# Optimization experiments

Hardware: AMD Instinct MI355X
Metric: run time of the kernel (lower is better)

The kernel has to match this reference:

```python
import jax, jax.numpy as jnp
from jax import lax
import numpy as np


D_MODEL = 1024
BATCH = 8
SEQ = 4096
DEPTH = 2

CTX_LEN = 256
GRID_W = 64
BLOCK = 128
WINDOW = 128
ROPE_BASE = 10000.0
EPS = 1e-6
N_MOD = 6
D_FF = 4 * D_MODEL

A_HEADS = 4
A_HEAD_DIM = D_MODEL // 8
A_WIDTH = A_HEADS * A_HEAD_DIM
A_GATES = 4 * A_HEADS
B_HEADS = 8
B_KV_HEADS = 2
B_HEAD_DIM = D_MODEL // 16
B_WIDTH = B_HEADS * B_HEAD_DIM
B_KV_WIDTH = B_KV_HEADS * B_HEAD_DIM
AB_IN = 4 * A_WIDTH + A_GATES + B_WIDTH + 2 * B_KV_WIDTH
AB_OUT = A_WIDTH + B_WIDTH
C_HEADS = 8
C_KV_HEADS = 2
C_HEAD_DIM = D_MODEL // 8
C_WIDTH = C_HEADS * C_HEAD_DIM
C_KV_WIDTH = C_KV_HEADS * C_HEAD_DIM
C_IN = C_WIDTH + 2 * C_KV_WIDTH


def rms_norm(x, g):
    xf = x.astype(jnp.float32)
    y = xf * lax.rsqrt(jnp.mean(xf * xf, axis=-1, keepdims=True) + EPS)
    return (y * g.astype(jnp.float32)).astype(x.dtype)


def modulate(x, g, mod, i):
    return rms_norm(x, g) * (1 + mod[:, :, i + 1]) + mod[:, :, i]


def sq_relu_mlp(h, w1, w2):
    return jnp.square(jax.nn.relu(h @ w1)) @ w2


def axial_rope_tables(n_tokens, head_dim):
    rows = n_tokens // GRID_W
    row = jnp.broadcast_to(jnp.arange(rows)[:, None], (rows, GRID_W)).reshape(n_tokens).astype(jnp.float32)
    col = jnp.broadcast_to(jnp.arange(GRID_W)[None, :], (rows, GRID_W)).reshape(n_tokens).astype(jnp.float32)
    pairs_per_axis = head_dim // 4
    inv_freq = ROPE_BASE ** (-jnp.arange(pairs_per_axis, dtype=jnp.float32) / pairs_per_axis)
    ang = jnp.concatenate([row[:, None] * inv_freq, col[:, None] * inv_freq], axis=-1)
    return jnp.cos(ang), jnp.sin(ang)


def apply_rope(x, cos, sin):
    half = x.shape[-1] // 2
    xf = x.astype(jnp.float32)
    x1, x2 = xf[..., :half], xf[..., half:]
    cs, sn = cos[:, None, :], sin[:, None, :]
    return jnp.concatenate([x1 * cs - x2 * sn, x2 * cs + x1 * sn], axis=-1).astype(x.dtype)


def gqa_attend(q, k, v, sink=None):
    b, tq, hq, d = q.shape
    hkv = k.shape[2]
    g = hq // hkv
    s = jnp.einsum('bqhgd,bkhd->bhgqk', q.reshape(b, tq, hkv, g, d), k).astype(jnp.float32) * d ** -0.5
    if sink is None:
        p = jax.nn.softmax(s, axis=-1)
    else:
        s_sink = jnp.broadcast_to(sink.astype(jnp.float32).reshape(1, hkv, g, 1, 1), s.shape[:-1] + (1,))
        p = jax.nn.softmax(jnp.concatenate([s, s_sink], axis=-1), axis=-1)[..., :-1]
    o = jnp.einsum('bhgqk,bkhd->bqhgd', p.astype(v.dtype), v)
    return o.reshape(b, tq, hq * d)


def banded_window_attention(q, k, v, k_ctx, v_ctx, sink):
    b, t, hq, d = q.shape
    hkv = k.shape[2]
    g = hq // hkv
    nb = t // BLOCK
    n_ctx = k_ctx.shape[1]
    nw = 3 * BLOCK
    scale = d ** -0.5
    qb = jnp.moveaxis(q.reshape(b, nb, BLOCK, hkv, g, d), 1, 0)

    def band(a):
        a = jnp.pad(a, ((0, 0), (BLOCK, BLOCK), (0, 0), (0, 0))).reshape(b, nb + 2, BLOCK, hkv, d)
        a = jnp.concatenate([a[:, :-2], a[:, 1:-1], a[:, 2:]], axis=2)
        return jnp.moveaxis(a, 1, 0)

    kw, vw = band(k), band(v)
    qpos = jnp.arange(nb)[:, None, None] * BLOCK + jnp.arange(BLOCK)[None, :, None]
    kpos = (jnp.arange(nb)[:, None, None] - 1) * BLOCK + jnp.arange(nw)[None, None, :]
    valid = (jnp.abs(kpos - qpos) <= WINDOW) & (kpos >= 0) & (kpos < t)
    sink_l = sink.astype(jnp.float32).reshape(1, hkv, g, 1, 1)

    def one_block(args):
        qn, kn, vn, valid_n = args
        s_win = jnp.einsum('bqhgd,bkhd->bhgqk', qn, kn).astype(jnp.float32) * scale
        s_win = jnp.where(valid_n, s_win, -jnp.inf)
        s_ctx = jnp.einsum('bqhgd,bchd->bhgqc', qn, k_ctx).astype(jnp.float32) * scale
        s_sink = jnp.broadcast_to(sink_l, s_win.shape[:-1] + (1,))
        p = jax.nn.softmax(jnp.concatenate([s_win, s_ctx, s_sink], axis=-1), axis=-1).astype(v.dtype)
        o = (jnp.einsum('bhgqk,bkhd->bqhgd', p[..., :nw], vn)
             + jnp.einsum('bhgqc,bchd->bqhgd', p[..., nw:nw + n_ctx], v_ctx))
        return o.reshape(b, BLOCK, hq * d)

    o = lax.map(one_block, (qb, kw, vw, valid))
    return jnp.moveaxis(o, 0, 1).reshape(b, t, hq * d)


def mlstm_dir(q, k, v, log_i, log_f, state):
    n_chunks = q.shape[2] // BLOCK

    def to_chunks(a):
        a = a.reshape(a.shape[:2] + (n_chunks, BLOCK) + a.shape[3:])
        return jnp.moveaxis(a, 2, 0)

    lower = jnp.tril(jnp.ones((BLOCK, BLOCK), dtype=bool))

    def step(carry, inp):
        c_mat, n_vec, m = carry
        qc, kc, vc, ic, fc = inp
        bcum = jnp.cumsum(fc, axis=-1)
        d_log = jnp.where(lower, bcum[..., :, None] - bcum[..., None, :] + ic[..., None, :], -jnp.inf)
        inter_log = bcum + m[..., None]
        m_t = jnp.maximum(inter_log, jnp.max(d_log, axis=-1))
        inter_w = jnp.exp(inter_log - m_t)
        s = jnp.einsum('bhtd,bhsd->bhts', qc, kc) * jnp.exp(d_log - m_t[..., None])
        num = inter_w[..., None] * jnp.einsum('bhtd,bhde->bhte', qc, c_mat) + jnp.einsum('bhts,bhse->bhte', s, vc)
        den = inter_w * jnp.einsum('bhtd,bhd->bht', qc, n_vec) + jnp.sum(s, axis=-1)
        h = num / jnp.maximum(jnp.abs(den), jnp.exp(-m_t))[..., None]
        b_last = bcum[..., -1]
        w_log = b_last[..., None] - bcum + ic
        m_new = jnp.maximum(b_last + m, jnp.max(w_log, axis=-1))
        carry_w = jnp.exp(b_last + m - m_new)
        w = jnp.exp(w_log - m_new[..., None])
        c_new = carry_w[..., None, None] * c_mat + jnp.einsum('bhs,bhsd,bhse->bhde', w, kc, vc)
        n_new = carry_w[..., None] * n_vec + jnp.einsum('bhs,bhsd->bhd', w, kc)
        return (c_new, n_new, m_new), h

    state, h = lax.scan(step, state, (to_chunks(q), to_chunks(k), to_chunks(v), to_chunks(log_i), to_chunks(log_f)))
    h = jnp.moveaxis(h, 0, 2)
    return h.reshape(h.shape[:2] + (-1, h.shape[-1])), state


def mlstm_bidir(q, k, v, gates, state_f, state_b):
    li_f, lf_f, li_b, lf_b = gates
    h_f, st_f = mlstm_dir(q, k, v, li_f, lf_f, state_f)
    flip = lambda a: jnp.flip(a, axis=2)
    h_b, st_b = mlstm_dir(flip(q), flip(k), flip(v), flip(li_b), flip(lf_b), state_b)
    return h_f + flip(h_b), st_f, st_b


def ab_mixer(h_ctx, h_lat, w_in, gate_b, a_norm_g, q_norm_g, k_norm_g, sink, w_out, need_ctx):
    batch = h_lat.shape[0]
    sizes = [A_WIDTH] * 4 + [A_GATES, B_WIDTH, B_KV_WIDTH]
    bounds = [int(s) for s in np.cumsum(sizes)]

    def project(h):
        t = h.shape[1]
        qa, ka, va, oa, ga, qb, kb, vb = jnp.split(h @ w_in, bounds, axis=-1)
        heads_a = lambda a: a.reshape(batch, t, A_HEADS, A_HEAD_DIM).transpose(0, 2, 1, 3).astype(jnp.float32)
        qa, ka, va = heads_a(qa), heads_a(ka) * A_HEAD_DIM ** -0.5, heads_a(va)
        g = (ga + gate_b).astype(jnp.float32).reshape(batch, t, 4, A_HEADS).transpose(2, 0, 3, 1)
        gates = (g[0], jax.nn.log_sigmoid(g[1]), g[2], jax.nn.log_sigmoid(g[3]))
        qb = rms_norm(qb.reshape(batch, t, B_HEADS, B_HEAD_DIM), q_norm_g)
        kb = rms_norm(kb.reshape(batch, t, B_KV_HEADS, B_HEAD_DIM), k_norm_g)
        vb = vb.reshape(batch, t, B_KV_HEADS, B_HEAD_DIM)
        return (qa, ka, va, gates), oa, (qb, kb, vb)

    def mlstm_out(h, oa):
        h = rms_norm(h.transpose(0, 2, 1, 3), a_norm_g.reshape(A_HEADS, A_HEAD_DIM))
        return (h.reshape(h.shape[0], h.shape[1], A_WIDTH) * jax.nn.sigmoid(oa)).astype(oa.dtype)

    a_c, oa_c, (qb_c, kb_c, vb_c) = project(h_ctx)
    a_l, oa_l, (qb_l, kb_l, vb_l) = project(h_lat)
    zero = (jnp.zeros((batch, A_HEADS, A_HEAD_DIM, A_HEAD_DIM), jnp.float32),
            jnp.zeros((batch, A_HEADS, A_HEAD_DIM), jnp.float32),
            jnp.zeros((batch, A_HEADS), jnp.float32))
    ha_c, st_f, st_b = mlstm_bidir(*a_c, zero, zero)
    ha_l, _, _ = mlstm_bidir(*a_l, st_f, st_b)
    cos, sin = axial_rope_tables(h_lat.shape[1], B_HEAD_DIM)
    qb_l, kb_l = apply_rope(qb_l, cos, sin), apply_rope(kb_l, cos, sin)
    ob_l = banded_window_attention(qb_l, kb_l, vb_l, kb_c, vb_c, sink)
    y_lat = jnp.concatenate([mlstm_out(ha_l, oa_l), ob_l.astype(oa_l.dtype)], axis=-1) @ w_out
    y_ctx = None
    if need_ctx:
        ob_c = gqa_attend(qb_c, kb_c, vb_c, sink)
        y_ctx = jnp.concatenate([mlstm_out(ha_c, oa_c), ob_c.astype(oa_c.dtype)], axis=-1) @ w_out
    return y_ctx, y_lat


def c_mixer(h_ctx, h_lat, w_in, q_norm_g, k_norm_g, w_out, need_ctx):
    def project(h):
        b, t, _ = h.shape
        q, k, v = jnp.split(h @ w_in, [C_WIDTH, C_WIDTH + C_KV_WIDTH], axis=-1)
        q = rms_norm(q.reshape(b, t, C_HEADS, C_HEAD_DIM), q_norm_g)
        k = rms_norm(k.reshape(b, t, C_KV_HEADS, C_HEAD_DIM), k_norm_g)
        return q, k, v.reshape(b, t, C_KV_HEADS, C_HEAD_DIM)

    q_c, k_c, v_c = project(h_ctx)
    q_l, k_l, v_l = project(h_lat)
    b, t = h_lat.shape[:2]
    cos, sin = axial_rope_tables(t, C_HEAD_DIM)
    q_l, k_l = apply_rope(q_l, cos, sin), apply_rope(k_l, cos, sin)
    k_all = jnp.concatenate([k_c, k_l], axis=1)
    v_all = jnp.concatenate([v_c, v_l], axis=1)
    q_blocks = jnp.moveaxis(q_l.reshape(b, t // BLOCK, BLOCK, C_HEADS, C_HEAD_DIM), 1, 0)
    o = lax.map(lambda qb: gqa_attend(qb, k_all, v_all), q_blocks)
    y_lat = jnp.moveaxis(o, 0, 1).reshape(b, t, C_WIDTH) @ w_out
    y_ctx = gqa_attend(q_c, k_c, v_c) @ w_out if need_ctx else None
    return y_ctx, y_lat


def setup_inputs(seed: int = 0) -> dict:
    key = jax.random.key(seed)
    ks = jax.random.split(key, 24)
    n_even = (DEPTH + 1) // 2
    n_odd = DEPTH // 2
    f32 = jnp.float32
    nrm = lambda k, shape, scale: jax.random.normal(k, shape, f32) * scale
    gain = lambda k, shape: 1.0 + 0.05 * jax.random.normal(k, shape, f32)
    gate_b = jnp.concatenate([
        nrm(ks[9], (n_even, A_HEADS), 0.1),
        jax.random.uniform(ks[10], (n_even, A_HEADS), f32, 3.0, 6.0),
        nrm(ks[11], (n_even, A_HEADS), 0.1),
        jax.random.uniform(ks[12], (n_even, A_HEADS), f32, 3.0, 6.0)], axis=-1)
    return {
        'x': nrm(ks[0], (BATCH, SEQ, D_MODEL), 1.0),
        'c': nrm(ks[1], (BATCH, D_MODEL), 1.0),
        'ctx': nrm(ks[2], (BATCH, CTX_LEN, D_MODEL), 1.0),
        'c_ctx': nrm(ks[3], (D_MODEL,), 1.0),
# ... rest of the reference not shown
```

## Files before the change

kernel.hip:

```cpp
#include <hip/hip_runtime.h>
#include <hip/hip_cooperative_groups.h>
#include <cstdio>
#include <cstdint>
namespace cg = cooperative_groups;
namespace pg8 {
#define PG8_LAS __attribute__((address_space(3)))
typedef unsigned short bf16_t;
typedef short bf16x8 __attribute__((ext_vector_type(8)));
typedef float f32x4 __attribute__((ext_vector_type(4)));
typedef unsigned u32x4 __attribute__((ext_vector_type(4)));
constexpr int BM = 256, BK = 64, HALF = 128, HTB = HALF * BK * 2  , STAGE_BYTES = 8 * HTB, NXCD = 8, WGM = 8;

__host__ __device__ __forceinline__ int lds_byte(int r, int c) { const int st = (r >> 4) * 2 + (c >> 5), rr = r & 15, cc = c & 31, ob = rr * 64 + cc * 2; return st * 1024 + (ob ^ (((ob >> 9) & 1) << 5)); }
__host__ __device__ __forceinline__ void stage_rc(int b, int& R, int& C) { const int st = b / 1024, sb = b % 1024, swz = sb ^ (((sb >> 9) & 1) << 5); R = (st >> 1) * 16 + swz / 64; C = (st & 1) * 32 + (swz % 64) / 2; }
__host__ __device__ __forceinline__ int perm32(int rho) { const int n = rho >> 4, i = rho & 15; return 8 * (i >> 2) + 4 * n + (i & 3); }

struct Unit { int pm, pn; };
struct Gemm { const bf16_t* A; const bf16_t* Bt; int M, N, K; };

struct StaticOrder {
    int nM, nN, nwg, G, c, lo, hi;
    __host__ __device__ void init(int M, int N, int G_, int c_) { nM = M / BM; nN = N / BM; nwg = nM * nN; G = G_; c = c_; lo = 0; hi = nwg; }
    __host__ __device__ void range(int lo_, int hi_) { lo = lo_; hi = hi_ < nwg ? hi_ : nwg; }
    __host__ __device__ bool next(int i, Unit& u) const {
// ... 229 lines not shown
        bf16* hb = Hn + (size_t)grow0 * DM;
        float ssq[2][4];
#pragma unroll
        for (int ai = 0; ai < 2; ++ai)
#pragma unroll
            for (int m = 0; m < 4; ++m) ssq[ai][m] = 0.f;
#pragma unroll
        for (int bj = 0; bj < 2; ++bj) { const int col = u.pn * 256 + bj * 128 + wc * 32 + 8 * fq;
            const f32x4 g0 = *(const f32x4*)(gp + col), g1 = *(const f32x4*)(gp + col + 4);
            const f32x4 w0 = *(const f32x4*)(gnext + col) * (*(const f32x4*)(scp + col) + 1.f), w1 = *(const f32x4*)(gnext + col + 4) * (*(const f32x4*)(scp + col + 4) + 1.f);
#pragma unroll
            for (int ai = 0; ai < 2; ++ai) {
            f32x4 rr0[4], rr1[4];
#pragma unroll
                for (int m = 0; m < 4; ++m) { const int ro = (ai * 128 + wr * 64 + m * 16 + fr) * DM + col; rr0[m] = *(const f32x4*)(s + ro); rr1[m] = *(const f32x4*)(s + ro + 4); }
            asm volatile("" ::: "memory");
#pragma unroll
                for (int m = 0; m < 4; ++m) { const int ro = (ai * 128 + wr * 64 + m * 16 + fr) * DM + col;
                    const f32x4 r0 = rr0[m], r1 = rr1[m];
                    const f32x4 x0 = r0 + g0 * acc[ai][bj][m][0], x1 = r1 + g1 * acc[ai][bj][m][1];
                    *(f32x4*)(d + ro) = x0; *(f32x4*)(d + ro + 4) = x1;
                    ssq[ai][m] += (x0[0] * x0[0] + x0[1] * x0[1]) + (x0[2] * x0[2] + x0[3] * x0[3]) + (x1[0] * x1[0] + x1[1] * x1[1]) + (x1[2] * x1[2] + x1[3] * x1[3]);
                    const f32x4 h0 = x0 * w0, h1 = x1 * w1;
                    u32x4 w; w.x = cvtpk(h0[0], h0[1]); w.y = cvtpk(h0[2], h0[3]); w.z = cvtpk(h1[0], h1[1]); w.w = cvtpk(h1[2], h1[3]);
                    *(u32x4*)(hb + ro) = w; } } }
#pragma unroll
        for (int ai = 0; ai < 2; ++ai)
#pragma unroll
            for (int m = 0; m < 4; ++m) { float q = ssq[ai][m]; q += __shfl_xor(q, 16); q += __shfl_xor(q, 32);
                if (fq == 0) atomicAdd(rss + grow0 + ai * 128 + wr * 64 + m * 16 + fr, q); }
    }
};
template <int ACT> struct EpiStoreN {
    static constexpr bool PERM = true, AFTER_DRAIN = false;
    bf16* O; int ldc; const float* rss; const float* bias; int row_base;
    DI void operator()(const f32x4 (&acc)[2][2][4][2], const pg8::Unit& u, int wr, int wc, int fr, int fq) const {
        const int lrow0 = u.pm * 256 + wr * 64 + fr, grow0 = row_base + u.pm * 256, col0 = u.pn * 256 + wc * 32 + 8 * fq;
        bf16* Ou = O + (size_t)(u.pm * 256) * ldc + u.pn * 256;
        const int mrow = grow0 < NCTX ? 8 : (grow0 - NCTX) >> 12;
        float rstd[2][4];
#pragma unroll
        for (int ai = 0; ai < 2; ++ai)
#pragma unroll
            for (int m = 0; m < 4; ++m) rstd[ai][m] = rsqrtf(rss[row_base + lrow0 + ai * 128 + m * 16] * (1.f / DM) + EPS);
        const float* bp = bias + mrow * 4096 + col0;
        f32x4 bb[2][2];
#pragma unroll
        for (int bj = 0; bj < 2; ++bj) { bb[bj][0] = *(const f32x4*)(bp + bj * 128); bb[bj][1] = *(const f32x4*)(bp + bj * 128 + 4); }
        asm volatile("" ::: "memory");
#pragma unroll
        for (int bj = 0; bj < 2; ++bj) { const f32x4 b0 = bb[bj][0], b1 = bb[bj][1];
#pragma unroll
            for (int ai = 0; ai < 2; ++ai)
#pragma unroll
                for (int m = 0; m < 4; ++m) {
                    f32x4 v0 = acc[ai][bj][m][0] * rstd[ai][m] + b0, v1 = acc[ai][bj][m][1] * rstd[ai][m] + b1;
                    if (ACT == 1) {
#pragma unroll
                        for (int e = 0; e < 4; ++e) { float a = fmaxf(v0[e], 0.f), b = fmaxf(v1[e], 0.f); v0[e] = a * a; v1[e] = b * b; } }
                    u32x4 w; w.x = cvtpk(v0[0], v0[1]); w.y = cvtpk(v0[2], v0[3]); w.z = cvtpk(v1[0], v1[1]); w.w = cvtpk(v1[2], v1[3]);
                    *(u32x4*)(Ou + (wr * 64 + fr + ai * 128 + m * 16) * ldc + wc * 32 + 8 * fq + bj * 128) = w; } }
    }
};
template <class Epi> DI void run_gemm_rng_(LAS unsigned char* lds, const bf16* A, const bf16* Bt, int M, int N, int K, const Epi& E, int G, int c, int lo, int hi, int tid) {
    pg8::Gemm g{A, Bt, M, N, K}; pg8::StaticOrder S; S.init(M, N, G, c); S.range(lo, hi);
    pg8::gemm_phase<Epi, pg8::StaticOrder, true, true>(lds, g, S, E, tid);
}

DI void transpose_item(const float* __restrict__ W, int ldw, int K, bf16* WT, int nblk, LAS float* scr, int item, int lane) {
    const int kb = item / nblk, nb = item - kb * nblk, k0 = 64 * kb, n0 = 32 * nb;
    float wv[32];
#pragma unroll
    for (int i = 0; i < 32; ++i) wv[i] = W[(size_t)(k0 + 2 * i + (lane >> 5)) * ldw + n0 + (lane & 31)];
#pragma unroll
    for (int i = 0; i < 32; ++i) scr[(2 * i + (lane >> 5)) * 33 + (lane & 31)] = wv[i];
    LDS_WAIT();
    const int c = lane & 7;
#pragma unroll
    for (int j = 0; j < 4; ++j) { const int n = (lane >> 3) + 8 * j; const LAS float* s = scr + (8 * c) * 33 + n;
        u32x4 o; o.x = cvtpk(s[0], s[33]); o.y = cvtpk(s[66], s[99]); o.z = cvtpk(s[132], s[165]); o.w = cvtpk(s[198], s[231]);
        *(u32x4*)(WT + (size_t)(n0 + n) * K + k0 + 8 * c) = o; }
    LDS_WAIT();
}
DI void phase_prologue(const Params& p, LAS unsigned char* lds, int tid, int lane, int wave) {
    unsigned char* ws = p.ws;
    float* MOD = (float*)(ws + WS_MOD);
    for (int item = blockIdx.x; item < 192; item += gridDim.x) {
        const int l = item / 96, cgp = item - l * 96;
        LAS float* sl = (LAS float*)lds; LAS float* part = sl + 9 * 1024;
        for (int i = tid; i < 9 * 1024; i += 512) { const int r = i >> 10, k = i & 1023; const float cv = r < 8 ? p.in[1][r * 1024 + k] : p.in[3][k]; sl[i] = cv / (1.f + __expf(-cv)); }
        __syncthreads();
        const float* aw = p.in[4] + (size_t)l * 1024 * NMODC + cgp * 64 + lane;
        float acc[9];
#pragma unroll
        for (int r = 0; r < 9; ++r) acc[r] = 0.f;
        const int kbase = wave * 128;
#pragma unroll 32
        for (int k = 0; k < 128; ++k) { const float w = aw[(size_t)(kbase + k) * NMODC];
#pragma unroll
            for (int r = 0; r < 9; ++r) acc[r] += sl[r * 1024 + kbase + k] * w; }
#pragma unroll
        for (int r = 0; r < 9; ++r) part[(wave * 9 + r) * 64 + lane] = acc[r];
        __syncthreads();
        for (int i = tid; i < 576; i += 512) { const int r = i >> 6, cl = i & 63; float s = p.in[5][l * NMODC + cgp * 64 + cl];
#pragma unroll
            for (int kg = 0; kg < 8; ++kg) s += part[(kg * 9 + r) * 64 + cl];
            MOD[(l * 9 + r) * NMODC + cgp * 64 + cl] = s; }
        __syncthreads();
    }
    { float* rss = (float*)(ws + WS_RSS); for (int i = blockIdx.x * 512 + tid; i < 3 * MTOT; i += gridDim.x * 512) rss[i] = 0.f; }
    { bf16* WG = (bf16*)(ws + WS_WG);
      for (int idx = blockIdx.x * 512 + tid; idx < 16 * 1024; idx += gridDim.x * 512) { const int g = idx & 15, k = idx >> 4;
          const float w = p.in[8][(size_t)k * AB_IN_W + 2048 + g]; const bf16 hi = f2bf(w); const bf16 lo = f2bf(w - bf2f(hi));
          WG[g * 1024 + k] = hi; WG[16 * 1024 + g * 1024 + k] = lo; } }
    LAS float* scr = (LAS float*)(lds + wave * 16384);
    const int gw = blockIdx.x * 8 + wave, NGW = gridDim.x * 8;
    constexpr int I0 = 16 * 64, I1 = 16 * 24, I2 = 16 * 32, I3 = 16 * 48, I4 = 16 * 32, I5 = 16 * 128, I6 = 64 * 32;
    constexpr int NITEMS = I0 + I1 + I2 + I3 + I4 + 2 * I5 + 2 * I6;
    for (int it = gw; it < NITEMS; it += NGW) {
        int r = it;
        if (r < I0) { transpose_item(p.in[8], AB_IN_W, 1024, (bf16*)(ws + WS_WIN0), 64, scr, r, lane); continue; } r -= I0;
        if (r < I1) { transpose_item(p.in[8] + 2064, AB_IN_W, 1024, (bf16*)(ws + WS_WIN0) + (size_t)2048 * 1024, 24, scr, r, lane); continue; } r -= I1;
        if (r < I2) { transpose_item(p.in[14], 1024, 1024, (bf16*)(ws + WS_WOUT0), 32, scr, r, lane); continue; } r -= I2;
        if (r < I3) { transpose_item(p.in[15], NIN1, 1024, (bf16*)(ws + WS_WIN1), 48, scr, r, lane); continue; } r -= I3;
        if (r < I4) { transpose_item(p.in[18], 1024, 1024, (bf16*)(ws + WS_WOUT1), 32, scr, r, lane); continue; } r -= I4;
        if (r < 2 * I5) { const int l = r / I5; r -= l * I5; transpose_item(p.in[19] + (size_t)l * 1024 * DFF, DFF, 1024, (bf16*)(ws + WS_W1) + (size_t)l * DFF * 1024, 128, scr, r, lane); continue; } r -= 2 * I5;
        { const int l = r / I6; r -= l * I6; transpose_item(p.in[20] + (size_t)l * DFF * 1024, 1024, DFF, (bf16*)(ws + WS_W2) + (size_t)l * DFF * 1024, 32, scr, r, lane); }
    }
}

DI float log_sigmoid(float x) { return -(fmaxf(-x, 0.f) + log1pf(__expf(-fabsf(x)))); }
template <bool GATES>
DI void phase_norm(const Params& p, LAS unsigned char* lds, const float* srcC, const float* srcL, const float* gn, const float* modL, int si, bf16* H,
                   int row_lo, int row_hi, int tid, int lane, int wave) {
    const int gw = blockIdx.x * 8 + wave, NGW = gridDim.x * 8;
    for (int row = row_lo + gw; row < row_hi; row += 2 * NGW) {
        const int rowB = row + NGW; const bool hasB = rowB < row_hi;
        const float* xa; const float* xb; int ma, mb;
        if (row < NCTX) { xa = srcC + (size_t)row * DM; ma = 8; } else { xa = srcL + (size_t)(row - NCTX) * DM; ma = (row - NCTX) >> 12; }
        const int rb = hasB ? rowB : row;
        if (rb < NCTX) { xb = srcC + (size_t)rb * DM; mb = 8; } else { xb = srcL + (size_t)(rb - NCTX) * DM; mb = (rb - NCTX) >> 12; }
        f32x4 va[4], vb[4]; float sa = 0.f, sb = 0.f;
#pragma unroll
        for (int j = 0; j < 4; ++j) { va[j] = ((const f32x4*)xa)[lane + 64 * j]; vb[j] = ((const f32x4*)xb)[lane + 64 * j]; }
        const float* sha = modL + ma * NMODC + si * DM; const float* shb = modL + mb * NMODC + si * DM;
        f32x4 gg[4], sca[4], tca[4], scb[4], tcb[4];
#pragma unroll
        for (int j = 0; j < 4; ++j) { gg[j] = ((const f32x4*)gn)[lane + 64 * j]; sca[j] = ((const f32x4*)(sha + DM))[lane + 64 * j]; tca[j] = ((const f32x4*)sha)[lane + 64 * j];
            scb[j] = ((const f32x4*)(shb + DM))[lane + 64 * j]; tcb[j] = ((const f32x4*)shb)[lane + 64 * j]; }
        asm volatile("" ::: "memory");
#pragma unroll
        for (int j = 0; j < 4; ++j) { sa += (va[j].x * va[j].x + va[j].y * va[j].y) + (va[j].z * va[j].z + va[j].w * va[j].w);
                                      sb += (vb[j].x * vb[j].x + vb[j].y * vb[j].y) + (vb[j].z * vb[j].z + vb[j].w * vb[j].w); }
#pragma unroll
        for (int o = 1; o < 64; o <<= 1) { sa += __shfl_xor(sa, o); sb += __shfl_xor(sb, o); }
        const float ra = rsqrtf(sa * (1.f / DM) + EPS), rbs = rsqrtf(sb * (1.f / DM) + EPS);
        bf16* ha = H + (size_t)row * DM; bf16* hb = H + (size_t)rb * DM;
#pragma unroll
        for (int j = 0; j < 4; ++j) {
            { const f32x4 v = va[j] * ra * gg[j] * (sca[j] + 1.f) + tca[j]; u32x2 o; o.x = cvtpk(v.x, v.y); o.y = cvtpk(v.z, v.w); ((u32x2*)ha)[lane + 64 * j] = o; }
            if (hasB) { const f32x4 v = vb[j] * rbs * gg[j] * (scb[j] + 1.f) + tcb[j]; u32x2 o; o.x = cvtpk(v.x, v.y); o.y = cvtpk(v.z, v.w); ((u32x2*)hb)[lane + 64 * j] = o; }
        }
    }
}

DI void phase_gates(const Params& p, LAS unsigned char* lds, const bf16* H, int tid, int lane, int wave, int bidx, int nblk) {
    constexpr int GP = 1032;
    LAS bf16* Ws = (LAS bf16*)lds;
    const bf16* WG = (const bf16*)(p.ws + WS_WG);
    __syncthreads();
    for (int i = tid; i < 32 * 128; i += 512) { const int rw = i >> 7, c = i & 127; *(LAS u32x4*)(Ws + rw * GP + c * 8) = *(const u32x4*)(WG + rw * 1024 + c * 8); }
    __syncthreads();
    float* GT = (float*)(p.ws + WS_GATES);
    const int r = lane & 31, hh = lane >> 5;
    const int gw = bidx * 8 + wave, NGW = nblk * 8;
    const float gb = p.in[9][r & 15];
    for (int tile = gw; tile < MTOT / 32; tile += NGW) {
        const int row0 = 32 * tile;
        const bf16* ap = H + (size_t)(row0 + r) * DM + 8 * hh;
        const LAS bf16* bh = Ws + (r & 15) * GP + 8 * hh; const LAS bf16* bl = bh + 16 * GP;
        f32x16 acc = zero16();
#pragma unroll 1
        for (int kg = 0; kg < 4; ++kg) { bf16x8 af[16];
#pragma unroll
            for (int q = 0; q < 16; ++q) af[q] = *(const bf16x8*)(ap + 16 * (16 * kg + q));
            asm volatile("" ::: "memory");
#pragma unroll
            for (int q = 0; q < 16; ++q) { const int ks = 16 * kg + q;
                acc = MFMA32(af[q], *(const LAS bf16x8*)(bh + 16 * ks), acc); acc = MFMA32(af[q], *(const LAS bf16x8*)(bl + 16 * ks), acc); } }
        if (r < 16) {
#pragma unroll
            for (int i = 0; i < 16; ++i) { float gv = acc[i] + gb; if ((r >> 2) & 1) gv = log_sigmoid(gv); GT[(size_t)(row0 + crow(i, hh)) * 16 + r] = gv; } }
    }
    __syncthreads();
}


DI void phase_bias(const Params& p, int lane, int wave) {
    const float* MOD = (const float*)(p.ws + WS_MOD); float* BIAS = (float*)(p.ws + WS_BIAS);
    const int gw = blockIdx.x * 8 + wave, NGW = gridDim.x * 8;
    for (int it = gw; it < 4096 + 1536 + 4096; it += NGW) {
        int which, n; const bf16* WT; const float* sh;
        if (it < 4096) { which = 0; n = it; WT = (const bf16*)(p.ws + WS_W1); sh = MOD + 3 * DM; }
        else if (it < 4096 + 1536) { which = 1; n = it - 4096; WT = (const bf16*)(p.ws + WS_WIN1); sh = MOD + 9 * NMODC; }
        else { which = 2; n = it - 4096 - 1536; WT = (const bf16*)(p.ws + WS_W1) + (size_t)DFF * DM; sh = MOD + 9 * NMODC + 3 * DM; }
        const u32x4 w0 = *(const u32x4*)(WT + (size_t)n * DM + lane * 16), w1 = *(const u32x4*)(WT + (size_t)n * DM + lane * 16 + 8);
        float wf[16];
        wf[0] = __uint_as_float(w0.x << 16); wf[1] = __uint_as_float(w0.x & 0xffff0000u); wf[2] = __uint_as_float(w0.y << 16); wf[3] = __uint_as_float(w0.y & 0xffff0000u);
        wf[4] = __uint_as_float(w0.z << 16); wf[5] = __uint_as_float(w0.z & 0xffff0000u); wf[6] = __uint_as_float(w0.w << 16); wf[7] = __uint_as_float(w0.w & 0xffff0000u);
        wf[8] = __uint_as_float(w1.x << 16); wf[9] = __uint_as_float(w1.x & 0xffff0000u); wf[10] = __uint_as_float(w1.y << 16); wf[11] = __uint_as_float(w1.y & 0xffff0000u);
        wf[12] = __uint_as_float(w1.z << 16); wf[13] = __uint_as_float(w1.z & 0xffff0000u); wf[14] = __uint_as_float(w1.w << 16); wf[15] = __uint_as_float(w1.w & 0xffff0000u);
        float mine = 0.f;
        f32x4 s4[9][4];
#pragma unroll
        for (int r = 0; r < 9; ++r)
#pragma unroll
            for (int q = 0; q < 4; ++q) s4[r][q] = *(const f32x4*)(sh + r * NMODC + lane * 16 + 4 * q);
        float av[9];
#pragma unroll
        for (int r = 0; r < 9; ++r) { float a = 0.f;
#pragma unroll
            for (int q = 0; q < 4; ++q) a += s4[r][q][0] * wf[4 * q] + s4[r][q][1] * wf[4 * q + 1] + s4[r][q][2] * wf[4 * q + 2] + s4[r][q][3] * wf[4 * q + 3];
            av[r] = a; }
#pragma unroll
        for (int o = 1; o < 64; o <<= 1) {
#pragma unroll
            for (int r = 0; r < 9; ++r) av[r] += __shfl_xor(av[r], o); }
#pragma unroll
        for (int r = 0; r < 9; ++r) if (lane == r) mine = av[r];
        if (lane < 9) BIAS[(which * 9 + lane) * 4096 + n] = mine;
    }
}


DI void phase_post1(bf16* QKV, const float* qg, const float* kg, bf16* K1, bf16* V1, int lane, int wave, int row_lo, int row_hi, int bidx, int nblk) {
    constexpr int HD = 128, PPA = 32, NH = 10, pitch = NIN1, R = 2;
    const int gw = bidx * 8 + wave, NGW = nblk * 8;
    const float gq0 = qg[lane], gq1 = qg[lane + 64], gk0 = kg[lane], gk1 = kg[lane + 64];
    const int fi = lane & (PPA - 1); const float invf = exp2f(-(float)fi * (13.287712379549449f / (float)PPA));
    for (int row0 = row_lo + gw; row0 < row_hi; row0 += R * NGW) {
        int rows[R]; bool ok[R], lat[R]; int bb[R], key[R]; float cs[R], sn[R]; bf16* base[R];
        float x1[R][NH], x2[R][NH], ss[R][NH]; bf16 vv[R][4];
#pragma unroll
        for (int q = 0; q < R; ++q) { rows[q] = row0 + q * NGW; ok[q] = rows[q] < row_hi; if (!ok[q]) rows[q] = row0;
            lat[q] = rows[q] >= NCTX; const int tt = (rows[q] - NCTX) & (SEQ - 1);
            if (lat[q]) { bb[q] = (rows[q] - NCTX) >> 12; key[q] = CTXL + tt; } else { bb[q] = rows[q] >> 8; key[q] = rows[q] & 255; }
            cs[q] = 1.f; sn[q] = 0.f;
            if (lat[q]) { const float ang = (float)(lane < PPA ? (tt >> 6) : (tt & 63)) * invf; cs[q] = __cosf(ang); sn[q] = __sinf(ang); }
            base[q] = QKV + (size_t)rows[q] * pitch;
#pragma unroll
            for (int hq = 0; hq < NH; ++hq) { x1[q][hq] = bf2f(base[q][hq * HD + lane]); x2[q][hq] = bf2f(base[q][hq * HD + lane + 64]); }
#pragma unroll
            for (int j = 0; j < 4; ++j) vv[q][j] = base[q][1280 + 64 * j + lane]; }
        asm volatile("" ::: "memory");
#pragma unroll
        for (int q = 0; q < R; ++q)
#pragma unroll
            for (int hq = 0; hq < NH; ++hq) ss[q][hq] = x1[q][hq] * x1[q][hq] + x2[q][hq] * x2[q][hq];
#pragma unroll
        for (int o = 1; o < 64; o <<= 1) {
#pragma unroll
            for (int q = 0; q < R; ++q)
#pragma unroll
                for (int hq = 0; hq < NH; ++hq) ss[q][hq] += __shfl_xor(ss[q][hq], o); }
#pragma unroll
        for (int q = 0; q < R; ++q) if (ok[q]) {
#pragma unroll
            for (int hq = 0; hq < NH; ++hq) if (hq >= 8 || lat[q]) {
                const float rs = rsqrtf(ss[q][hq] * (1.f / (float)HD) + EPS);
                const float y1 = x1[q][hq] * rs * (hq < 8 ? gq0 : gk0), y2 = x2[q][hq] * rs * (hq < 8 ? gq1 : gk1);
                bf16* dst = hq < 8 ? base[q] + hq * HD : K1 + ((size_t)(bb[q] * 2 + (hq - 8)) * KVLEN + key[q]) * HD;
                dst[lane] = f2bf(y1 * cs[q] - y2 * sn[q]); dst[lane + 64] = f2bf(y2 * cs[q] + y1 * sn[q]); }
            bf16* vd0 = V1 + ((size_t)(bb[q] * 2) * KVLEN + key[q]) * HD; bf16* vd1 = V1 + ((size_t)(bb[q] * 2 + 1) * KVLEN + key[q]) * HD;
            vd0[lane] = vv[q][0]; vd0[lane + 64] = vv[q][1]; vd1[lane] = vv[q][2]; vd1[lane + 64] = vv[q][3]; }
    }
}

template <int HD>
DI void phase_post(bf16* QKV, int pitch, int qcol, int nq, int kcol, int nk, int vcol, const float* qg, const float* kg, bf16* VT, bool q_for_ctx,
                   LAS unsigned char* lds, int tid, int lane, int wave, int row_lo = 0, int row_hi = MTOT, int tile_lo = 0, int tile_hi = MTOT / 64) {
    constexpr int PPA = HD / 4, NH = 10, R = 2;
    const int gw = blockIdx.x * 8 + wave, NGW = gridDim.x * 8;
    float gq0, gq1 = 0.f, gk0, gk1 = 0.f;
    gq0 = qg[lane]; gk0 = kg[lane]; if (HD == 128) { gq1 = qg[lane + 64]; gk1 = kg[lane + 64]; }
// ... 713 lines not shown
            xb_add(&bar[XB_XGEN(b.x)], 1u);
            asm volatile("s_waitcnt vmcnt(0)" ::: "memory");
        } else {
            XB_SPIN(xb_ld(&bar[XB_XGEN(b.x)]) == gen, bar);
            __builtin_amdgcn_fence(__ATOMIC_ACQUIRE, "agent");
            asm volatile("s_waitcnt vmcnt(0)" ::: "memory");
        }
    }
    __syncthreads();
}
DI void sub_barrier(unsigned* cnt, unsigned n, int tid) {
    asm volatile("s_waitcnt vmcnt(0)" ::: "memory");
    __syncthreads();
    if (tid == 0) {
        __builtin_amdgcn_fence(__ATOMIC_RELEASE, "agent");
        asm volatile("s_waitcnt vmcnt(0)" ::: "memory");
        (void)xb_add(cnt, 1u);
        unsigned sp = 0u; while (xb_ld(cnt) < n) { __builtin_amdgcn_s_sleep(1); if (++sp > (1u << 22)) break; }
        __builtin_amdgcn_fence(__ATOMIC_ACQUIRE, "agent");
        asm volatile("s_waitcnt vmcnt(0)" ::: "memory");
    }
    __syncthreads();
}
#ifndef REP_X1
#define REP_X1 1
#endif
#ifndef REP_X2
#define REP_X2 1
#endif
#ifndef REP_X3
#define REP_X3 1
#endif
#ifndef REP_SYNC
#define REP_SYNC 1
#endif
#ifndef REP_ATTNC
#define REP_ATTNC 1
#endif
#ifndef REP_MLSTM
#define REP_MLSTM 1
#endif
#ifndef REP_SWA
#define REP_SWA 1
#endif
#ifndef REP_UP1
#define REP_UP1 1
#endif
#ifndef REP_NORM
#define REP_NORM 1
#endif
#ifndef REP_PROL
#define REP_PROL 1
#endif
#define GSYNC() do { FRESH_IDS(); for (int s_ = 0; s_ < REP_SYNC; ++s_) xcd_barrier(xbar, tid); } while (0)
__global__ void __launch_bounds__(512, 2) fwd_kernel(Params p) {
    extern __shared__ __attribute__((aligned(16))) unsigned char lds_raw[];
    LAS unsigned char* lds = (LAS unsigned char*)lds_raw;
    cg::grid_group grid = cg::this_grid();
#define FRESH_IDS() int tid_ = wave_s * 64 + fresh_lane(); asm volatile("" : "+v"(tid_)); const int tid = tid_, lane = tid & 63, wave = wave_s; (void)tid; (void)lane; (void)wave
#define run_gemm(...) run_gemm_rng_(__VA_ARGS__, (int)gridDim.x, (int)blockIdx.x, 0, 0x7fffffff, tid)
#define run_gemm_gc(...) run_gemm_rng_(__VA_ARGS__, 0, 0x7fffffff, tid)
#define run_gemm_rng(...) run_gemm_rng_(__VA_ARGS__, tid)
    const int wave_s = __builtin_amdgcn_readfirstlane((int)threadIdx.x >> 6);
    unsigned char* ws = p.ws;
    bf16* WIN0 = (bf16*)(ws + WS_WIN0); bf16* WOUT0 = (bf16*)(ws + WS_WOUT0); bf16* WIN1 = (bf16*)(ws + WS_WIN1); bf16* WOUT1 = (bf16*)(ws + WS_WOUT1);
    bf16* W1 = (bf16*)(ws + WS_W1); bf16* W2 = (bf16*)(ws + WS_W2);
    const float* MOD0 = (const float*)(ws + WS_MOD); const float* MOD1 = MOD0 + 9 * NMODC;
    float* XC = (float*)(ws + WS_XC); bf16* VT = (bf16*)(ws + WS_VT); bf16* H = (bf16*)(ws + WS_H); bf16* OC = (bf16*)(ws + WS_OCAT); bf16* BIG = (bf16*)(ws + WS_BIG);
    const float* x = p.in[0]; const float* ctx = p.in[2];

    unsigned* barw = (unsigned*)(ws + WS_BAR);
    volatile LAS unsigned* bst = (volatile LAS unsigned*)(lds + LDS_BYTES - 16);
    { FRESH_IDS();
      if (tid < 2) bst[tid] = 0u;
      if (blockIdx.x == 0) for (int i = tid; i < 4096; i += 512) barw[i] = 0u; }
    for (int rep_ = 0; rep_ < REP_PROL; ++rep_) { FRESH_IDS();
        phase_prologue(p, lds, tid, lane, wave);
    }
    grid.sync();
    XcdBarrier xbar; { FRESH_IDS(); xbar = xcd_barrier_post(barw, bst, tid); }
    float* RSS = (float*)(ws + WS_RSS); const float* BIAS = (const float*)(ws + WS_BIAS);
    for (int rep_ = 0; rep_ < REP_NORM; ++rep_) { FRESH_IDS(); __syncthreads();
        phase_norm<false>(p, lds, ctx, x, p.in[6], MOD0, 0, H, 0, MTOT, tid, lane, wave);
        phase_bias(p, lane, wave);
    }
    GSYNC();
    { FRESH_IDS();
        run_gemm(lds, H, WIN0, MTOT, NIN0, DM, EpiStore<0>{BIG, NIN0});
        phase_gates(p, lds, H, tid, lane, wave, (int)blockIdx.x, (int)gridDim.x);
    }
    GSYNC();
    for (int rep_ = 0; rep_ < REP_MLSTM; ++rep_) {
    { FRESH_IDS();
        if (rep_ == 0) phase_post<64>(BIG, NIN0, 2048, 8, 2560, 2, 2688, p.in[11], p.in[12], VT, true, lds, tid, lane, wave);
        for (int rx_ = 0; rx_ < REP_X1; ++rx_) for (int item = blockIdx.x; item < 32 * NCH; item += gridDim.x) mlstm_x1(p, lds, item, tid, lane, wave);
    }
    GSYNC();
    { FRESH_IDS();
        const int G_ = (int)gridDim.x, nx3 = 32 * NCH, heavy = nx3 % G_, SWA_N = 1024 + 64;
        const int SWA_B = (heavy > 0 && G_ > heavy) ? 2 * (G_ - heavy) : 0, SWA_A = SWA_B < SWA_N ? SWA_N - SWA_B : SWA_N;
        if (((int)blockIdx.x & 1) == 0) for (int rx_ = 0; rx_ < REP_X2; ++rx_) mlstm_x2(p, tid);
        for (int rep_s = 0; rep_s < REP_SWA; ++rep_s)
        for (int item = (int)blockIdx.x; item < SWA_A; item += G_) {
            if (item < 1024) attn_item<64, 1, 2>(BIG, NIN0, 2048, 2560, VT, OC, 512, p.in[13], lds, item, tid, lane, wave);
            else attn_item<64, 2, 2>(BIG, NIN0, 2048, 2560, VT, OC, 512, p.in[13], lds, item - 1024, tid, lane, wave);
        }
        if (((int)blockIdx.x & 1) == 1) for (int rx_ = 0; rx_ < REP_X2; ++rx_) mlstm_x2(p, tid);
    }
    GSYNC();
    { FRESH_IDS();
        for (int rx_ = 0; rx_ < REP_X3; ++rx_) for (int item = blockIdx.x; item < 32 * NCH; item += gridDim.x) mlstm_x3(p, lds, item, tid, lane, wave);
        const int G_ = (int)gridDim.x, nx3 = 32 * NCH, heavy = nx3 % G_, SWA_N = 1024 + 64;
        const int SWA_B = (heavy > 0 && G_ > heavy) ? 2 * (G_ - heavy) : 0, SWA_A = SWA_B < SWA_N ? SWA_N - SWA_B : SWA_N;
        if (SWA_A < SWA_N && (int)blockIdx.x >= heavy)
            for (int item = SWA_A + (int)blockIdx.x - heavy; item < SWA_N; item += G_ - heavy) {
                if (item < 1024) attn_item<64, 1, 2>(BIG, NIN0, 2048, 2560, VT, OC, 512, p.in[13], lds, item, tid, lane, wave);
                else attn_item<64, 2, 2>(BIG, NIN0, 2048, 2560, VT, OC, 512, p.in[13], lds, item - 1024, tid, lane, wave);
            }
    }
    }
    GSYNC();
    { FRESH_IDS();
        run_gemm(lds, OC + (size_t)NCTX * DM, WOUT0, NLAT, DM, DM, EpiResidN{ctx, x, XC, p.out, MOD0, 2, NCTX, p.in[7], MOD0, 3, H, RSS});
    }
    GSYNC();
    { FRESH_IDS();
        const int NG1 = 32, bid = (int)blockIdx.x, G = (int)gridDim.x;
        const EpiStoreN<1> eup{BIG + (size_t)NCTX * DFF, DFF, RSS, BIAS, NCTX};
        if (bid < NG1) {
            run_gemm_gc(lds, OC, WOUT0, NCTX, DM, DM, EpiResidN{ctx, x, XC, p.out, MOD0, 2, 0, p.in[7], MOD0, 3, H, RSS}, NG1, bid);
            sub_barrier(barw + 3584, NG1, tid);
            run_gemm_gc(lds, H, W1, NCTX, DFF, DM, EpiStoreN<1>{BIG, DFF, RSS, BIAS, 0}, NG1, bid);
            run_gemm_rng(lds, H + (size_t)NCTX * DM, W1, NLAT, DFF, DM, eup, NG1, bid, 0, 96);
        } else {
            run_gemm_rng(lds, H + (size_t)NCTX * DM, W1, NLAT, DFF, DM, eup, G - NG1, bid - NG1, 96, 0x7fffffff);
        }
    }
    GSYNC();
    bf16* BIG1 = BIG + (size_t)16 * 1024 * 1024;
    const int GC = 32;
    { FRESH_IDS();
        run_gemm(lds, BIG + (size_t)NCTX * DFF, W2, NLAT, DM, DFF, EpiResidN{XC, p.out, XC, p.out, MOD0, 5, NCTX, p.in[6] + DM, MOD1, 0, H, RSS + MTOT});
    }
    GSYNC();
    { FRESH_IDS();
        if ((int)blockIdx.x < GC) run_gemm_gc(lds, BIG, W2, NCTX, DM, DFF, EpiResidN{XC, p.out, XC, p.out, MOD0, 5, 0, p.in[6] + DM, MOD1, 0, H, RSS + MTOT}, GC, (int)blockIdx.x);
        else run_gemm_gc(lds, H + (size_t)NCTX * DM, WIN1, NLAT, NIN1, DM, EpiStoreN<0>{BIG1 + (size_t)NCTX * NIN1, NIN1, RSS + MTOT, BIAS + 9 * 4096, NCTX}, (int)gridDim.x - GC, (int)blockIdx.x - GC);
    }
    GSYNC();
    { FRESH_IDS();
        if ((int)blockIdx.x < 48) { run_gemm_gc(lds, H, WIN1, NCTX, NIN1, DM, EpiStoreN<0>{BIG1, NIN1, RSS + MTOT, BIAS + 9 * 4096, 0}, 48, (int)blockIdx.x);
            sub_barrier(barw + 3600, 48, tid);
            phase_post1(BIG1, p.in[16], p.in[17], VT, (bf16*)(ws + WS_V1), lane, wave, 0, NCTX, (int)blockIdx.x, 48); }
        else phase_post1(BIG1, p.in[16], p.in[17], VT, (bf16*)(ws + WS_V1), lane, wave, NCTX, MTOT, (int)blockIdx.x - 48, (int)gridDim.x - 48);
    }
    GSYNC();
    for (int rep_ = 0; rep_ < REP_ATTNC; ++rep_) { FRESH_IDS();
        const int G_ = (int)gridDim.x, vcu = (G_ % 8 == 0) ? ((int)blockIdx.x & 7) * (G_ >> 3) + ((int)blockIdx.x >> 3) : (int)blockIdx.x;
        for (int item = vcu; item < 1024; item += G_) {
            const int qb = item & 15, head = (item >> 4) & 7, b = item >> 7, kvh = head >> 2;
            int tl = wave * 64 + fresh_lane(); asm volatile("" : "+v"(tl));
            const size_t qrow = (size_t)NCTX + (size_t)b * SEQ + qb * 256;
            __syncthreads();
            adb::attn_dense_body<adb::bf16>(BIG1 + qrow * NIN1 + head * 128, VT + (size_t)(b * 2 + kvh) * KVLEN * 128, (const bf16*)(ws + WS_V1) + (size_t)(b * 2 + kvh) * KVLEN * 128,
                                            OC + qrow * DM + head * 128, KVLEN, (char*)lds, tl);
        }
    }
    GSYNC();
    { FRESH_IDS();
        run_gemm(lds, OC + (size_t)NCTX * DM, WOUT1, NLAT, DM, DM, EpiResidN{XC, p.out, XC, p.out, MOD1, 2, NCTX, p.in[7] + DM, MOD1, 3, H, RSS + 2 * MTOT});
    }
    GSYNC();
    for (int rep_ = 0; rep_ < REP_UP1; ++rep_) { FRESH_IDS();
        run_gemm(lds, H + (size_t)NCTX * DM, W1 + (size_t)DFF * DM, NLAT, DFF, DM, EpiStoreN<1>{BIG, DFF, RSS + 2 * MTOT, BIAS + 2 * 9 * 4096, NCTX});
    }
    GSYNC();
    { FRESH_IDS();
        run_gemm(lds, BIG, W2 + (size_t)DFF * DM, NLAT, DM, DFF, EpiResid{XC, p.out, XC, p.out, MOD1, 5, NCTX});
    }
}

extern "C" void kernel_launch(void* const* d_in, const int* in_sizes, int n_in, void* d_out, int out_size, void* d_ws, size_t ws_size, hipStream_t stream) {
    static int grid = 0;
    if (grid == 0) {
        if (n_in != 21 || out_size != NLAT * DM || ws_size < WS_END) { fprintf(stderr, "kernel_launch: unexpected shapes (n_in %d out %d ws %zu)\n", n_in, out_size, ws_size); grid = -1; return; }
        int dev = 0, cus = 0, per_cu = 0;
        hipGetDevice(&dev); hipDeviceGetAttribute(&cus, hipDeviceAttributeMultiprocessorCount, dev);
        hipFuncSetAttribute((const void*)fwd_kernel, hipFuncAttributeMaxDynamicSharedMemorySize, LDS_BYTES);
        hipOccupancyMaxActiveBlocksPerMultiprocessor(&per_cu, (const void*)fwd_kernel, 512, LDS_BYTES);
        if (per_cu < 1) { fprintf(stderr, "kernel_launch: occupancy query says %d blocks per CU\n", per_cu); per_cu = 1; }
        grid = cus * per_cu;
    }
    if (grid < 0) return;
    Params p{};
    for (int i = 0; i < 21; ++i) p.in[i] = (const float*)d_in[i];
    p.out = (float*)d_out; p.ws = (unsigned char*)d_ws;
    void* args[] = {&p};
    hipError_t e = hipLaunchCooperativeKernel((const void*)fwd_kernel, dim3(grid), dim3(512), args, LDS_BYTES, stream);
    if (e != hipSuccess) fprintf(stderr, "cooperative launch failed: %s (grid %d)\n", hipGetErrorString(e), grid);
}
```

Baseline: 2.837 ms.

## Defer layer-1 weight transposes and bias precompute into later underutilized phases

The prologue now transposes only the weights needed early. The layer-1 out-projection and layer-1 MLP weight transposes move into the blocks that run the WIN1 GEMM alongside the W2 GEMM. The third section of the bias precompute moves into the blocks that run phase_post1 for latent rows. The aim is to shorten the critical prologue and norm phases by filling idle time in later phases, at the risk of lengthening those phases if they were not actually slack.

Result: no change. 2.839 ms, median of 2 (+0.1%).

```diff
diff --git a/kernel.hip b/kernel.hip
--- a/kernel.hip
+++ b/kernel.hip
@@ -335,6 +335,20 @@
         *(u32x4*)(WT + (size_t)(n0 + n) * K + k0 + 8 * c) = o; }
     LDS_WAIT();
 }
+constexpr int TR_I0 = 16 * 64, TR_I1 = 16 * 24, TR_I2 = 16 * 32, TR_I3 = 16 * 48, TR_I4 = 16 * 32, TR_I5 = 16 * 128, TR_I6 = 64 * 32;
+constexpr int TR_EARLY = TR_I0 + TR_I1 + TR_I2 + TR_I3 + TR_I5 + TR_I6, TR_ALL = TR_EARLY + TR_I4 + TR_I5 + TR_I6;
+DI void transpose_any(const Params& p, LAS float* scr, int it, int lane) {
+    unsigned char* ws = p.ws; int r = it;
+    if (r < TR_I0) { transpose_item(p.in[8], AB_IN_W, 1024, (bf16*)(ws + WS_WIN0), 64, scr, r, lane); return; } r -= TR_I0;
+    if (r < TR_I1) { transpose_item(p.in[8] + 2064, AB_IN_W, 1024, (bf16*)(ws + WS_WIN0) + (size_t)2048 * 1024, 24, scr, r, lane); return; } r -= TR_I1;
+    if (r < TR_I2) { transpose_item(p.in[14], 1024, 1024, (bf16*)(ws + WS_WOUT0), 32, scr, r, lane); return; } r -= TR_I2;
+    if (r < TR_I3) { transpose_item(p.in[15], NIN1, 1024, (bf16*)(ws + WS_WIN1), 48, scr, r, lane); return; } r -= TR_I3;
+    if (r < TR_I5) { transpose_item(p.in[19], DFF, 1024, (bf16*)(ws + WS_W1), 128, scr, r, lane); return; } r -= TR_I5;
+    if (r < TR_I6) { transpose_item(p.in[20], 1024, DFF, (bf16*)(ws + WS_W2), 32, scr, r, lane); return; } r -= TR_I6;
+    if (r < TR_I4) { transpose_item(p.in[18], 1024, 1024, (bf16*)(ws + WS_WOUT1), 32, scr, r, lane); return; } r -= TR_I4;
+    if (r < TR_I5) { transpose_item(p.in[19] + (size_t)1024 * DFF, DFF, 1024, (bf16*)(ws + WS_W1) + (size_t)DFF * 1024, 128, scr, r, lane); return; } r -= TR_I5;
+    transpose_item(p.in[20] + (size_t)DFF * 1024, 1024, DFF, (bf16*)(ws + WS_W2) + (size_t)DFF * 1024, 32, scr, r, lane);
+}
 DI void phase_prologue(const Params& p, LAS unsigned char* lds, int tid, int lane, int wave) {
     unsigned char* ws = p.ws;
     float* MOD = (float*)(ws + WS_MOD);
@@ -368,18 +382,7 @@
           WG[g * 1024 + k] = hi; WG[16 * 1024 + g * 1024 + k] = lo; } }
     LAS float* scr = (LAS float*)(lds + wave * 16384);
     const int gw = blockIdx.x * 8 + wave, NGW = gridDim.x * 8;
-    constexpr int I0 = 16 * 64, I1 = 16 * 24, I2 = 16 * 32, I3 = 16 * 48, I4 = 16 * 32, I5 = 16 * 128, I6 = 64 * 32;
-    constexpr int NITEMS = I0 + I1 + I2 + I3 + I4 + 2 * I5 + 2 * I6;
-    for (int it = gw; it < NITEMS; it += NGW) {
-        int r = it;
-        if (r < I0) { transpose_item(p.in[8], AB_IN_W, 1024, (bf16*)(ws + WS_WIN0), 64, scr, r, lane); continue; } r -= I0;
-        if (r < I1) { transpose_item(p.in[8] + 2064, AB_IN_W, 1024, (bf16*)(ws + WS_WIN0) + (size_t)2048 * 1024, 24, scr, r, lane); continue; } r -= I1;
-        if (r < I2) { transpose_item(p.in[14], 1024, 1024, (bf16*)(ws + WS_WOUT0), 32, scr, r, lane); continue; } r -= I2;
-        if (r < I3) { transpose_item(p.in[15], NIN1, 1024, (bf16*)(ws + WS_WIN1), 48, scr, r, lane); continue; } r -= I3;
-        if (r < I4) { transpose_item(p.in[18], 1024, 1024, (bf16*)(ws + WS_WOUT1), 32, scr, r, lane); continue; } r -= I4;
-        if (r < 2 * I5) { const int l = r / I5; r -= l * I5; transpose_item(p.in[19] + (size_t)l * 1024 * DFF, DFF, 1024, (bf16*)(ws + WS_W1) + (size_t)l * DFF * 1024, 128, scr, r, lane); continue; } r -= 2 * I5;
-        { const int l = r / I6; r -= l * I6; transpose_item(p.in[20] + (size_t)l * DFF * 1024, 1024, DFF, (bf16*)(ws + WS_W2) + (size_t)l * DFF * 1024, 32, scr, r, lane); }
-    }
+    for (int it = gw; it < TR_EARLY; it += NGW) transpose_any(p, scr, it, lane);
 }
 
 DI float log_sigmoid(float x) { return -(fmaxf(-x, 0.f) + log1pf(__expf(-fabsf(x)))); }
@@ -449,10 +452,10 @@
 }
 
 
-DI void phase_bias(const Params& p, int lane, int wave) {
+DI void phase_bias(const Params& p, int lane, int wave, int it_lo, int it_hi, int bidx, int nblk) {
     const float* MOD = (const float*)(p.ws + WS_MOD); float* BIAS = (float*)(p.ws + WS_BIAS);
-    const int gw = blockIdx.x * 8 + wave, NGW = gridDim.x * 8;
-    for (int it = gw; it < 4096 + 1536 + 4096; it += NGW) {
+    const int gw = bidx * 8 + wave, NGW = nblk * 8;
+    for (int it = it_lo + gw; it < it_hi; it += NGW) {
         int which, n; const bf16* WT; const float* sh;
         if (it < 4096) { which = 0; n = it; WT = (const bf16*)(p.ws + WS_W1); sh = MOD + 3 * DM; }
         else if (it < 4096 + 1536) { which = 1; n = it - 4096; WT = (const bf16*)(p.ws + WS_WIN1); sh = MOD + 9 * NMODC; }
@@ -1332,7 +1335,7 @@
     float* RSS = (float*)(ws + WS_RSS); const float* BIAS = (const float*)(ws + WS_BIAS);
     for (int rep_ = 0; rep_ < REP_NORM; ++rep_) { FRESH_IDS(); __syncthreads();
         phase_norm<false>(p, lds, ctx, x, p.in[6], MOD0, 0, H, 0, MTOT, tid, lane, wave);
-        phase_bias(p, lane, wave);
+        phase_bias(p, lane, wave, 0, 4096 + 1536, (int)blockIdx.x, (int)gridDim.x);
     }
     GSYNC();
     { FRESH_IDS();
@@ -1395,14 +1398,17 @@
     GSYNC();
     { FRESH_IDS();
         if ((int)blockIdx.x < GC) run_gemm_gc(lds, BIG, W2, NCTX, DM, DFF, EpiResidN{XC, p.out, XC, p.out, MOD0, 5, 0, p.in[6] + DM, MOD1, 0, H, RSS + MTOT}, GC, (int)blockIdx.x);
-        else run_gemm_gc(lds, H + (size_t)NCTX * DM, WIN1, NLAT, NIN1, DM, EpiStoreN<0>{BIG1 + (size_t)NCTX * NIN1, NIN1, RSS + MTOT, BIAS + 9 * 4096, NCTX}, (int)gridDim.x - GC, (int)blockIdx.x - GC);
+        else { run_gemm_gc(lds, H + (size_t)NCTX * DM, WIN1, NLAT, NIN1, DM, EpiStoreN<0>{BIG1 + (size_t)NCTX * NIN1, NIN1, RSS + MTOT, BIAS + 9 * 4096, NCTX}, (int)gridDim.x - GC, (int)blockIdx.x - GC);
+            LAS float* scr = (LAS float*)(lds + wave * 16384);
+            for (int it = TR_EARLY + ((int)blockIdx.x - GC) * 8 + wave; it < TR_ALL; it += ((int)gridDim.x - GC) * 8) transpose_any(p, scr, it, lane); }
     }
     GSYNC();
     { FRESH_IDS();
         if ((int)blockIdx.x < 48) { run_gemm_gc(lds, H, WIN1, NCTX, NIN1, DM, EpiStoreN<0>{BIG1, NIN1, RSS + MTOT, BIAS + 9 * 4096, 0}, 48, (int)blockIdx.x);
             sub_barrier(barw + 3600, 48, tid);
             phase_post1(BIG1, p.in[16], p.in[17], VT, (bf16*)(ws + WS_V1), lane, wave, 0, NCTX, (int)blockIdx.x, 48); }
-        else phase_post1(BIG1, p.in[16], p.in[17], VT, (bf16*)(ws + WS_V1), lane, wave, NCTX, MTOT, (int)blockIdx.x - 48, (int)gridDim.x - 48);
+        else { phase_post1(BIG1, p.in[16], p.in[17], VT, (bf16*)(ws + WS_V1), lane, wave, NCTX, MTOT, (int)blockIdx.x - 48, (int)gridDim.x - 48);
+            phase_bias(p, lane, wave, 4096 + 1536, 4096 + 1536 + 4096, (int)blockIdx.x - 48, (int)gridDim.x - 48); }
     }
     GSYNC();
     for (int rep_ = 0; rep_ < REP_ATTNC; ++rep_) { FRESH_IDS();
```
